# Kernel tuning notes

Hardware: AMD Instinct MI355X
Metric: run time of the kernel (lower is better)

## Reference

```python
import jax
import jax.numpy as jnp
from jax import lax


D_MODEL = 2048
BATCH = 1
SEQ = 8192
DEPTH = 2

CTX_LEN = 256
GRID_W = 64
Q_BLOCK = 128
ROPE_BASE = 10000.0
EPS = 1e-6
N_BRANCH = 4
BRANCH_W = 1024
CONV_W = 1024
CONV_K = 3
GQA_HEADS = 8
GQA_KV_HEADS = 2
GQA_GROUP = GQA_HEADS // GQA_KV_HEADS
GQA_HEAD_DIM = 128
GQA_KV_W = GQA_KV_HEADS * GQA_HEAD_DIM
MLA_HEADS = 8
MLA_Q_RANK = 512
MLA_KV_RANK = 512
MLA_NOPE = 128
MLA_ROPE = 64
MLA_V = 128
SGU_W = 1024
SGU_GROUPS = 8
SGU_CHUNK = 128
D_FF = 4 * D_MODEL

KV_COLS = 2 * GQA_KV_W + MLA_KV_RANK + MLA_ROPE
Q_COLS = GQA_HEADS * GQA_HEAD_DIM + MLA_Q_RANK
A_COLS = 3 * CONV_W
D_COLS = 2 * SGU_W
G_COLS = N_BRANCH * D_MODEL
IN_COLS = KV_COLS + Q_COLS + A_COLS + D_COLS + G_COLS
IN_SPLITS = (KV_COLS, KV_COLS + Q_COLS, KV_COLS + Q_COLS + A_COLS, KV_COLS + Q_COLS + A_COLS + D_COLS)
KV_SPLITS = (GQA_KV_W, 2 * GQA_KV_W, 2 * GQA_KV_W + MLA_KV_RANK)
Q_SPLITS = (GQA_HEADS * GQA_HEAD_DIM,)


def rms_norm(x, g):
    xf = x.astype(jnp.float32)
    y = xf * lax.rsqrt(jnp.mean(xf * xf, axis=-1, keepdims=True) + EPS)
    return (y * g.astype(jnp.float32)).astype(x.dtype)


def layer_norm(x, g, b):
    xf = x.astype(jnp.float32)
    mu = jnp.mean(xf, axis=-1, keepdims=True)
    xc = xf - mu
    y = xc * lax.rsqrt(jnp.mean(xc * xc, axis=-1, keepdims=True) + EPS)
    return (y * g.astype(jnp.float32) + b.astype(jnp.float32)).astype(x.dtype)


def modulate(x, g, shift, scale):
    return rms_norm(x, g) * (1 + scale) + shift


def adaln(cond, w, b):
    m = jax.nn.silu(cond) @ w + b
    if m.ndim == 2:
        m = m[:, None, :]
    return jnp.split(m, 6, axis=-1)


def axial_angles(n_tok, rot_dim):
    n_rows = n_tok // GRID_W
    row = jnp.repeat(jnp.arange(n_rows), GRID_W).astype(jnp.float32)
    col = jnp.tile(jnp.arange(GRID_W), n_rows).astype(jnp.float32)
    axis_dim = rot_dim // 2
    inv = ROPE_BASE ** (-jnp.arange(0, axis_dim, 2, dtype=jnp.float32) / axis_dim)
    return row[:, None] * inv, col[:, None] * inv


def rope_axis(x, ang):
    cos = jnp.cos(ang)[None, :, None, :].astype(x.dtype)
    sin = jnp.sin(ang)[None, :, None, :].astype(x.dtype)
    x1, x2 = jnp.split(x, 2, axis=-1)
    return jnp.concatenate([x1 * cos - x2 * sin, x1 * sin + x2 * cos], axis=-1)


def axial_rope(x, ang_row, ang_col):
    x_row, x_col = jnp.split(x, 2, axis=-1)
    return jnp.concatenate([rope_axis(x_row, ang_row), rope_axis(x_col, ang_col)], axis=-1)


def block_attention(q, k, v):
    B, S = q.shape[0], q.shape[1]
    n_blk = S // Q_BLOCK
    scale = q.shape[-1] ** -0.5
    qb = q.reshape((B, n_blk, Q_BLOCK) + q.shape[2:]).swapaxes(0, 1)

    def one_block(q_blk):
        s = jnp.einsum('bqhgd,bthd->bhgqt', q_blk, k).astype(jnp.float32) * scale
        p = jax.nn.softmax(s, axis=-1).astype(v.dtype)
        return jnp.einsum('bhgqt,bthe->bqhge', p, v)

    out = lax.map(one_block, qb)
    return out.swapaxes(0, 1).reshape((B, S) + out.shape[3:])


def short_conv(x, w):
    S = x.shape[1]
    pad = CONV_K // 2
    xp = jnp.pad(x, ((0, 0), (pad, pad), (0, 0)))
    out = xp[:, 0:S] * w[0]
    for tap in range(1, CONV_K):
        out = out + xp[:, tap:tap + S] * w[tap]
    return out


def spatial_gating(u, v, ln_g, ln_b, w_s, b_s):
    B, S, _ = v.shape
    n_chunk = S // SGU_CHUNK
    v = layer_norm(v, ln_g, ln_b)
    vc = v.reshape(B, n_chunk, SGU_CHUNK, SGU_GROUPS, SGU_W // SGU_GROUPS)
    mixed = jnp.einsum('gpq,bnqgc->bnpgc', w_s, vc) + b_s.T[:, :, None]
    return u * mixed.reshape(B, S, SGU_W)


def attn_kv(p_kv, lp, rope_b, rope_c):
    B, S, _ = p_kv.shape
    k_b, v_b, c_kv, k_r = jnp.split(p_kv, KV_SPLITS, axis=-1)
    k_b = rms_norm(k_b.reshape(B, S, GQA_KV_HEADS, GQA_HEAD_DIM), lp['k_norm_g'])
    v_b = v_b.reshape(B, S, GQA_KV_HEADS, GQA_HEAD_DIM)
    c_kv = rms_norm(c_kv, lp['mla_kv_norm_g'])
    kv = (c_kv @ lp['w_ukv']).reshape(B, S, MLA_HEADS, MLA_NOPE + MLA_V)
    k_nope, v_c = jnp.split(kv, (MLA_NOPE,), axis=-1)
    k_r = k_r[:, :, None, :]
    if rope_b is not None:
        k_b = axial_rope(k_b, *rope_b)
        k_r = axial_rope(k_r, *rope_c)
    k_c = jnp.concatenate([k_nope, jnp.broadcast_to(k_r, (B, S, MLA_HEADS, MLA_ROPE))], axis=-1)
    return k_b, v_b, k_c, v_c


def attn_q(p_q, lp, rope_b, rope_c):
    B, S, _ = p_q.shape
    q_b, c_q = jnp.split(p_q, Q_SPLITS, axis=-1)
    q_b = rms_norm(q_b.reshape(B, S, GQA_HEADS, GQA_HEAD_DIM), lp['q_norm_g'])
    c_q = rms_norm(c_q, lp['mla_q_norm_g'])
    q_c = (c_q @ lp['w_uq']).reshape(B, S, MLA_HEADS, MLA_NOPE + MLA_ROPE)
    q_nope, q_rope = jnp.split(q_c, (MLA_NOPE,), axis=-1)
    if rope_b is not None:
        q_b = axial_rope(q_b, *rope_b)
        q_rope = axial_rope(q_rope, *rope_c)
    q_b = q_b.reshape(B, S, GQA_KV_HEADS, GQA_GROUP, GQA_HEAD_DIM)
    q_c = jnp.concatenate([q_nope, q_rope], axis=-1)[:, :, :, None, :]
    return q_b, q_c


def token_mixer(h, lp, rope_b, rope_c, ctx_kv):
    B, S, _ = h.shape
    p = h @ lp['w_in']
    p_kv, p_q, p_a, p_d, p_g = jnp.split(p, IN_SPLITS, axis=-1)
    kv_self = attn_kv(p_kv, lp, rope_b, rope_c)
    if ctx_kv is None:
        k_b, v_b, k_c, v_c = kv_self
    else:
        k_b, v_b, k_c, v_c = [jnp.concatenate([kc, ks], axis=1) for kc, ks in zip(ctx_kv, kv_self)]
    q_b, q_c = attn_q(p_q, lp, rope_b, rope_c)
    y_b = block_attention(q_b, k_b, v_b).reshape(B, S, BRANCH_W)
    y_c = block_attention(q_c, k_c, v_c).reshape(B, S, BRANCH_W)
    gate_b, gate_c, x_a = jnp.split(p_a, 3, axis=-1)
    y_a = gate_b * short_conv(gate_c * x_a, lp['conv_w'])
    u, v = jnp.split(jax.nn.gelu(p_d), 2, axis=-1)
    y_d = spatial_gating(u, v, lp['sgu_ln_g'], lp['sgu_ln_b'], lp['sgu_w_s'], lp['sgu_b_s'])
    gates = jax.nn.sigmoid(p_g + lp['b_gate']).reshape(B, S, N_BRANCH, D_MODEL)
    ys = jnp.stack([y_a, y_b, y_c, y_d], axis=2)
    branch = jnp.einsum('bsie,ied->bsid', ys, lp['w_branch'])
    merged = jnp.sum(gates * branch, axis=2)
    return merged @ lp['w_out'], kv_self


def ffn(h, w1, w2):
    return jnp.square(jax.nn.relu(h @ w1)) @ w2


def setup_inputs(seed: int = 0) -> dict:
    key = jax.random.key(seed)
    ks = jax.random.split(key, 26)

    def nrm(i, shape, scale):
        return jax.random.normal(ks[i], shape, jnp.float32) * scale

    def gain(i, shape):
        return 1.0 + 0.02 * jax.random.normal(ks[i], shape, jnp.float32)

    L = DEPTH
    return {
        'x': nrm(0, (BATCH, SEQ, D_MODEL), 1.0),
        'c': nrm(1, (BATCH, D_MODEL), 1.0),
        'ctx': nrm(2, (BATCH, CTX_LEN, D_MODEL), 1.0),
        'c_ctx': nrm(3, (D_MODEL,), 1.0),
        'w_ada': nrm(4, (L, D_MODEL, 6 * D_MODEL), D_MODEL ** -0.5),
        'b_ada': nrm(5, (L, 6 * D_MODEL), 0.02),
        'norm_mix_g': gain(6, (L, D_MODEL)),
        'w_in': nrm(7, (L, D_MODEL, IN_COLS), D_MODEL ** -0.5),
        'b_gate': nrm(8, (L, G_COLS), 0.02),
        'conv_w': nrm(9, (L, CONV_K, CONV_W), CONV_K ** -0.5),
        'q_norm_g': gain(10, (L, GQA_HEAD_DIM)),
        'k_norm_g': gain(11, (L, GQA_HEAD_DIM)),
        'mla_q_norm_g': gain(12, (L, MLA_Q_RANK)),
        'mla_kv_norm_g': gain(13, (L, MLA_KV_RANK)),
        'w_uq': nrm(14, (L, MLA_Q_RANK, MLA_HEADS * (MLA_NOPE + MLA_ROPE)), MLA_Q_RANK ** -0.5),
        'w_ukv': nrm(15, (L, MLA_KV_RANK, MLA_HEADS * (MLA_NOPE + MLA_V)), MLA_KV_RANK ** -0.5),
        'sgu_ln_g': gain(16, (L, SGU_W)),
        'sgu_ln_b': nrm(17, (L, SGU_W), 0.02),
        'sgu_w_s': nrm(18, (L, SGU_GROUPS, SGU_CHUNK, SGU_CHUNK), SGU_CHUNK ** -0.5),
        'sgu_b_s': nrm(19, (L, SGU_GROUPS, SGU_CHUNK), 0.02),
        'w_branch': nrm(20, (L, N_BRANCH, BRANCH_W, D_MODEL), BRANCH_W ** -0.5),
        'w_out': nrm(21, (L, D_MODEL, D_MODEL), D_MODEL ** -0.5),
        'norm_ffn_g': gain(22, (L, D_MODEL)),
        'w_ff1': nrm(23, (L, D_MODEL, D_FF), D_MODEL ** -0.5),
        'w_ff2': nrm(24, (L, D_FF, D_MODEL), D_FF ** -0.5),
        'final_norm_g': gain(25, (D_MODEL,)),
    }


def reference(x, c, ctx, c_ctx, w_ada, b_ada, norm_mix_g, w_in, b_gate, conv_w, q_norm_g, k_norm_g,
              mla_q_norm_g, mla_kv_norm_g, w_uq, w_ukv, sgu_ln_g, sgu_ln_b, sgu_w_s, sgu_b_s,
              w_branch, w_out, norm_ffn_g, w_ff1, w_ff2, final_norm_g):
    S = x.shape[1]
    rope_b = axial_angles(S, GQA_HEAD_DIM)
    rope_c = axial_angles(S, MLA_ROPE)
    z = ctx
    for l in range(DEPTH):
        lp = {
            'w_in': w_in[l], 'b_gate': b_gate[l], 'conv_w': conv_w[l],
            'q_norm_g': q_norm_g[l], 'k_norm_g': k_norm_g[l],
            'mla_q_norm_g': mla_q_norm_g[l], 'mla_kv_norm_g': mla_kv_norm_g[l],
            'w_uq': w_uq[l], 'w_ukv': w_ukv[l],
            'sgu_ln_g': sgu_ln_g[l], 'sgu_ln_b': sgu_ln_b[l], 'sgu_w_s': sgu_w_s[l], 'sgu_b_s': sgu_b_s[l],
            'w_branch': w_branch[l], 'w_out': w_out[l],
        }
        sh1, sc1, g1, sh2, sc2, g2 = adaln(c, w_ada[l], b_ada[l])
        csh1, csc1, cg1, csh2, csc2, cg2 = adaln(c_ctx, w_ada[l], b_ada[l])
        hz = modulate(z, norm_mix_g[l], csh1, csc1)
        last = l == DEPTH - 1
        if last:
            ctx_kv = attn_kv(hz @ w_in[l][:, :KV_COLS], lp, None, None)
        else:
            mz, ctx_kv = token_mixer(hz, lp, None, None, None)
        hx = modulate(x, norm_mix_g[l], sh1, sc1)
        mx, _ = token_mixer(hx, lp, rope_b, rope_c, ctx_kv)
        x = x + g1 * mx
        x = x + g2 * ffn(modulate(x, norm_ffn_g[l], sh2, sc2), w_ff1[l], w_ff2[l])
        if not last:
            z = z + cg1 * mz
            z = z + cg2 * ffn(modulate(z, norm_ffn_g[l], csh2, csc2), w_ff1[l], w_ff2[l])
    return rms_norm(x, final_norm_g)
```

## Files before the change

### kernel.hip

```cpp
#include <hip/hip_runtime.h>
#include <hip/hip_cooperative_groups.h>
#include <cstdio>
#include <cstdint>
namespace cg = cooperative_groups;
#ifndef PHM
#define PHM 0xFFFF
#endif
#ifndef REP_F
#define REP_F 1
#endif
#ifndef REP_B
#define REP_B 1
#endif
#ifndef REP_J
#define REP_J 1
#endif
#ifndef REP_P0
#define REP_P0 1
#endif
#ifndef REP_SYNC
#define REP_SYNC 1
#endif
#ifndef REP_EW
#define REP_EW 1
#endif
#ifndef EN192
#define EN192 1
#endif
#ifndef EN128
#define EN128 1
#endif

#define LAS __attribute__((address_space(3)))
typedef unsigned short bf16_t;
typedef short bf16x8 __attribute__((ext_vector_type(8)));
typedef short s16x4 __attribute__((ext_vector_type(4)));
typedef float f32x4 __attribute__((ext_vector_type(4)));
typedef float f32x16 __attribute__((ext_vector_type(16)));
typedef unsigned u32x4 __attribute__((ext_vector_type(4)));
// ... 96 lines not shown
        int L = i * G + c;
        if (L < n0) { u.z = 0; u.pm = L % nM0; u.pn = L / nM0; return true; }
        L -= n0; if (L >= n1) return false;
        u.z = 1; u.pm = L % nM1; u.pn = L / nM1; return true;
    }
    __device__ __forceinline__ int nt(const Unit&) const { return K / BK; }
    __device__ __forceinline__ const char* aptr(const Unit& u) const { return (const char*)(u.z ? A1 : A0) + (size_t)u.pm * BM * K * 2; }
    __device__ __forceinline__ const char* bptr(const Unit& u) const { return (const char*)(u.z ? B1 : B0) + (size_t)u.pn * BM * K * 2; }
};

__device__ __forceinline__ float gelu_tanh(float x) { const float t = 1.5957691216057308f * (x + 0.044715f * x * x * x); return x / (1.f + __expf(-t)); }
__device__ __forceinline__ float sigmoidf(float x) { return 1.f / (1.f + __expf(-x)); }

struct EpiAct {
    static constexpr bool PERM = true;
    bf16_t* O0; int ld0; bf16_t* O1; int ld1; const float* bias; int bias_col0; int gelu_lo, sig_lo; int fixed_act;
    __device__ __forceinline__ void operator()(const f32x4 (&acc)[2][2][4][2], const Unit& u, int wr, int wc, int fr, int fq) const {
        bf16_t* base = u.z ? O1 : O0; const int ldc = u.z ? ld1 : ld0;
        const int act = fixed_act >= 0 ? fixed_act : (u.pn >= sig_lo ? 2 : (u.pn >= gelu_lo ? 1 : 0));
        const int row0 = u.pm * BM + wr * 64 + fr, col0 = u.pn * BM + wc * 32 + 8 * fq;
#pragma unroll
        for (int bj = 0; bj < 2; ++bj) {
            f32x4 b0 = (f32x4){0.f, 0.f, 0.f, 0.f}, b1 = b0;
            if (act == 2) { b0 = *(const f32x4*)(bias + (col0 + bj * HALF - bias_col0)); b1 = *(const f32x4*)(bias + (col0 + bj * HALF - bias_col0 + 4)); }
#pragma unroll
            for (int ai = 0; ai < 2; ++ai)
#pragma unroll
                for (int m = 0; m < 4; ++m) {
                    f32x4 v0 = acc[ai][bj][m][0], v1 = acc[ai][bj][m][1];
                    if (act == 1) {
#pragma unroll
                        for (int j = 0; j < 4; ++j) { v0[j] = gelu_tanh(v0[j]); v1[j] = gelu_tanh(v1[j]); }
                    } else if (act == 2) {
#pragma unroll
                        for (int j = 0; j < 4; ++j) { v0[j] = sigmoidf(v0[j] + b0[j]); v1[j] = sigmoidf(v1[j] + b1[j]); }
                    } else if (act == 3) {
#pragma unroll
                        for (int j = 0; j < 4; ++j) { float a = fmaxf(v0[j], 0.f), b = fmaxf(v1[j], 0.f); v0[j] = a * a; v1[j] = b * b; }
                    }
                    u32x4 w; w.x = cvt_pk_bf16(v0[0], v0[1]); w.y = cvt_pk_bf16(v0[2], v0[3]); w.z = cvt_pk_bf16(v1[0], v1[1]); w.w = cvt_pk_bf16(v1[2], v1[3]);
                    *(u32x4*)(base + (size_t)(row0 + ai * HALF + m * 16) * ldc + col0 + bj * HALF) = w;
                }
        }
    }
};
struct EpiGate {
    static constexpr bool PERM = true;
    const bf16_t* P; float* MRG; bf16_t* MG;
    __device__ __forceinline__ void operator()(const f32x4 (&acc)[2][2][4][2], const Unit& u, int wr, int wc, int fr, int fq) const {
        const int row0 = u.pm * BM + wr * 64 + fr, col0 = u.pn * BM + wc * 32 + 8 * fq; const int z = u.z;
#pragma unroll
        for (int ai = 0; ai < 2; ++ai)
#pragma unroll
            for (int m = 0; m < 4; ++m) {
                const size_t row = (size_t)(row0 + ai * HALF + m * 16);
#pragma unroll
                for (int bj = 0; bj < 2; ++bj) {
                    const int col = col0 + bj * HALF;
                    const bf16x8 g = *(const bf16x8*)(P + row * NINP + P_G + z * DM + col);
                    f32x4 v0 = acc[ai][bj][m][0], v1 = acc[ai][bj][m][1];
#pragma unroll
                    for (int j = 0; j < 4; ++j) { v0[j] *= bf2f_s(g[j]); v1[j] *= bf2f_s(g[4 + j]); }
                    float* mp = MRG + row * DM + col;
                    if (z > 0) { v0 += *(const f32x4*)mp; v1 += *(const f32x4*)(mp + 4); }
                    if (z < 3) { *(f32x4*)mp = v0; *(f32x4*)(mp + 4) = v1; }
                    else { u32x4 w; w.x = cvt_pk_bf16(v0[0], v0[1]); w.y = cvt_pk_bf16(v0[2], v0[3]); w.z = cvt_pk_bf16(v1[0], v1[1]); w.w = cvt_pk_bf16(v1[2], v1[3]);
                           *(u32x4*)(MG + row * DM + col) = w; }
                }
            }
    }
};
struct EpiRes {
    static constexpr bool PERM = false;
    const float* basex; const float* basez; float* out; const float* gx; const float* gz; int zpm; float* slab;
    __device__ __forceinline__ void operator()(const f32x4 (&acc)[2][2][4][2], const Unit& u, int wr, int wc, int fr, int fq) const {
        if (u.z) {
            float* o = slab + (size_t)(u.z - 1) * BM * DM; const int col0 = u.pn * BM + wc * 32 + 4 * fq;
#pragma unroll
            for (int bj = 0; bj < 2; ++bj)
#pragma unroll
                for (int n = 0; n < 2; ++n)
#pragma unroll
                    for (int ai = 0; ai < 2; ++ai)
#pragma unroll
                        for (int m = 0; m < 4; ++m) *(f32x4*)(o + (size_t)(ai * HALF + wr * 64 + m * 16 + fr) * DM + col0 + bj * HALF + n * 16) = acc[ai][bj][m][n];
            return;
        }
        const bool isz = (u.pm == zpm);
        const float* base = isz ? basez : basex + (size_t)u.pm * BM * DM; const float* gv = isz ? gz : gx;
        float* o = out + (size_t)u.pm * BM * DM;
// ... 93 lines not shown
            PG8_STAGE(PG8_SB(0, 1), b2 + hstep, voffB);
            PG8_WAIT_V(6); PG8_BAR; PG8_MMA(1, 1, At, B1); PG8_BAR;
            PG8_LDB(B0, 1, 0); PG8_SCHED; PG8_LDA(At, 1, 0); PG8_STAGE(PG8_SA(0, 1), a2 + hstep, voffA);
            PG8_WAIT_L(8); PG8_BAR; PG8_WAIT_L(0); PG8_MMA(0, 0, At, B0); PG8_BAR; PG8_SCHED;
            PG8_LDB(B1, 1, 1); PG8_STAGE(PG8_SB(1, 0), b3, voffB);
            PG8_BAR; PG8_WAIT_L(0); PG8_MMA(0, 1, At, B1); PG8_BAR;
            PG8_LDA(At, 1, 1); PG8_STAGE(PG8_SA(1, 0), a3, voffA);
            PG8_BAR; PG8_WAIT_L(0); PG8_MMA(1, 0, At, B0); PG8_BAR; PG8_SCHED;
            PG8_STAGE(PG8_SB(1, 1), b3 + hstep, voffB);
            PG8_WAIT_V(6); PG8_BAR; PG8_MMA(1, 1, At, B1); PG8_BAR;
            }
        }
        if constexpr (ALIGN_EPI) { if (wr == 0) PG8_BAR; }
        E(acc, cur, wr, wc, fr, fq);
        if (!has_next) break;
#pragma unroll
        for (int a = 0; a < 2; ++a)
#pragma unroll
            for (int b = 0; b < 2; ++b)
#pragma unroll
                for (int m = 0; m < 4; ++m)
#pragma unroll
                    for (int n = 0; n < 2; ++n) acc[a][b][m][n] = (f32x4){0.f, 0.f, 0.f, 0.f};
        cur = nxt; cA = nA; cB = nB; ++ui; nt = S.nt(cur);
        if constexpr (ALIGN_EPI) { if (wr == 1) PG8_BAR; }
    }
    PG8_WAIT_V(0);
    if constexpr (!ALIGN_EPI) { if (wr == 0) PG8_BAR; }
    PG8_BAR;
#undef PG8_SA
#undef PG8_SB
#undef PG8_STAGE
#undef PG8_LDA
#undef PG8_LDB
#undef PG8_MMA
#undef PG8_WAIT_V
#undef PG8_WAIT_L
#undef PG8_BAR
// ... 35 lines not shown
  float ps = 0;
#pragma unroll
  for (int r = 0; r < 16; ++r) ps += p0[r];
#pragma unroll
  for (int r = 0; r < 16; ++r) ps += p1[r];
  { auto rr = __builtin_amdgcn_permlane32_swap(__float_as_uint(ps), __float_as_uint(ps), false, false);
    ps = __uint_as_float(rr[0]) + __uint_as_float(rr[1]); }
  l_reg = l_reg * alpha + ps;
#define PK4(P, BASE, OUT) do { unsigned a0 = cvtpk(P[BASE + 0], P[BASE + 1]), a1 = cvtpk(P[BASE + 2], P[BASE + 3]);   \
    unsigned b0 = cvtpk(P[BASE + 4], P[BASE + 5]), b1 = cvtpk(P[BASE + 6], P[BASE + 7]);                              \
    auto r0 = __builtin_amdgcn_permlane32_swap(a0, b0, false, false); auto r1 = __builtin_amdgcn_permlane32_swap(a1, b1, false, false); \
    u32x4 w = {r0[0], r1[0], r0[1], r1[1]}; OUT = *reinterpret_cast<bf16x8*>(&w); } while (0)
  PK4(p0, 0, pa0); PK4(p0, 8, pa1); PK4(p1, 0, pa2); PK4(p1, 8, pa3);
#undef PK4
}
template <int DQ> __device__ __forceinline__ int kswz(int row, int colB) { return row * (DQ * 2) + (colB ^ ((row & 7) << 4)); }
template <int DQ> __device__ __forceinline__ void qkt(f32x16& p0, f32x16& p1, const char* Ks, const bf16x8* qr, const char* qx, const int (&kb)[4]) {
  p0 = f32x16{}; p1 = f32x16{};
#pragma unroll
  for (int d0 = 0; d0 < DQ / 16; ++d0) {
    bf16x8 b0 = *reinterpret_cast<const bf16x8*>(Ks + kb[d0 & 3] + (d0 >> 2) * 128);
    bf16x8 b1 = *reinterpret_cast<const bf16x8*>(Ks + kb[d0 & 3] + (d0 >> 2) * 128 + 32 * DQ * 2);
    bf16x8 q; if (d0 < 8) q = qr[d0]; else q = *reinterpret_cast<const bf16x8*>(qx + (d0 - 8) * 1024);
    p0 = __builtin_amdgcn_mfma_f32_32x32x16_bf16(b0, q, p0, 0, 0, 0);
    p1 = __builtin_amdgcn_mfma_f32_32x32x16_bf16(b1, q, p1, 0, 0, 0); }
}
__device__ __forceinline__ int v_st(int k, int c) { const int kk = (k & ~0xC) | ((k & 4) << 1) | ((k & 8) >> 1); return ((kk >> 3) * 4 + (c >> 5)) * 512 + ((kk & 7) * 32 + (c & 31)) * 2; }
__device__ __forceinline__ int v_rd_base(int lane) { return ((lane & 3) << 3) | (((lane >> 2) & 3) << 6) | (((lane >> 4) & 1) << 5) | (((lane >> 5) & 1) << 8); }
constexpr int v_rd_off(int d0, int ks, int half) { return d0 * 512 + ks * 4096 + half * 2048; }
template <int OFF> __device__ __forceinline__ s16x4 tr_read(int vb) {
  s16x4 r; asm volatile("ds_read_b64_tr_b16 %0, %1 offset:%2" : "=&v"(r) : "v"(vb), "i"(OFF) : "memory"); return r;
}
template <int D0> __device__ __forceinline__ void pv_one(f32x16& od, int vb, bf16x8 pa0, bf16x8 pa1, bf16x8 pa2, bf16x8 pa3) {
  const s16x4 l0 = tr_read<v_rd_off(D0, 0, 0)>(vb), h0 = tr_read<v_rd_off(D0, 0, 1)>(vb), l1 = tr_read<v_rd_off(D0, 1, 0)>(vb), h1 = tr_read<v_rd_off(D0, 1, 1)>(vb);
  const s16x4 l2 = tr_read<v_rd_off(D0, 2, 0)>(vb), h2 = tr_read<v_rd_off(D0, 2, 1)>(vb), l3 = tr_read<v_rd_off(D0, 3, 0)>(vb), h3 = tr_read<v_rd_off(D0, 3, 1)>(vb);
  asm volatile("s_waitcnt lgkmcnt(0)" ::: "memory"); SBAR();
#define PK(L, H) (bf16x8){L[0], L[1], L[2], L[3], H[0], H[1], H[2], H[3]}
  od = __builtin_amdgcn_mfma_f32_32x32x16_bf16(pa0, PK(l0, h0), od, 0, 0, 0);
  od = __builtin_amdgcn_mfma_f32_32x32x16_bf16(pa1, PK(l1, h1), od, 0, 0, 0);
  od = __builtin_amdgcn_mfma_f32_32x32x16_bf16(pa2, PK(l2, h2), od, 0, 0, 0);
  od = __builtin_amdgcn_mfma_f32_32x32x16_bf16(pa3, PK(l3, h3), od, 0, 0, 0);
#undef PK
}
__device__ __forceinline__ void pv_d0(f32x16* o, int vb, bf16x8 pa0, bf16x8 pa1, bf16x8 pa2, bf16x8 pa3) {
  pv_one<0>(o[0], vb, pa0, pa1, pa2, pa3); pv_one<1>(o[1], vb, pa0, pa1, pa2, pa3); pv_one<2>(o[2], vb, pa0, pa1, pa2, pa3); pv_one<3>(o[3], vb, pa0, pa1, pa2, pa3);
}

template <int DQ, int ldq, int ldk0, int ldk1, int ldv, int ldo>
__device__ __forceinline__ void attn_body(const bf16_t* __restrict__ Qb, const bf16_t* __restrict__ K0, const bf16_t* __restrict__ K1,
                                          const bf16_t* __restrict__ Vh, bf16_t* __restrict__ Ob, int seq, char* lds, bool ropeq, int qpos0, const float2* __restrict__ tabC) {
  constexpr size_t SHM_K = KVBLK * DQ * 2;
  int tid_ = threadIdx.x; asm volatile("" : "+v"(tid_));
  const int tid = tid_, wid = tid >> 6, lane = tid & 63, r32 = lane & 31, hi = lane >> 5;
  char* V_lds = lds; char* K_lds = lds + 2 * SHM_V;
  float* ws = (float*)(lds + 2 * SHM_V + 2 * SHM_K) + wid * 64; float* li_l = ws; float* al_l = ws + 32;
  float m_reg = -1e30f, l_reg = 0; f32x16 o[4] = {}; bf16x8 qr[8];
  const bf16_t* Qw = Qb + (long)(wid * QBLK + r32) * ldq + hi * 8;
#pragma unroll
  for (int d0 = 0; d0 < 8; ++d0) qr[d0] = *reinterpret_cast<const bf16x8*>(Qw + d0 * 16);
  char* qx = lds + 2 * SHM_V + 2 * SHM_K + 2048 + wid * 4096 + lane * 16;
  if constexpr (DQ == 192) {
    const int t = qpos0 + wid * QBLK + r32;
#pragma unroll
    for (int ax = 0; ax < 2; ++ax) {
      const int pos = ax ? (t & 63) : (t >> 6); const float2* tb = tabC + pos * 16 + hi * 8;
      bf16x8 a = *reinterpret_cast<const bf16x8*>(Qw + (8 + 2 * ax) * 16), b = *reinterpret_cast<const bf16x8*>(Qw + (9 + 2 * ax) * 16);
      if (ropeq) {
#pragma unroll
        for (int j = 0; j < 8; ++j) { const float2 cs = tb[j]; const float x1 = bf2f_s(a[j]), x2 = bf2f_s(b[j]);
          a[j] = (short)f2bf(x1 * cs.x - x2 * cs.y); b[j] = (short)f2bf(x1 * cs.y + x2 * cs.x); }
      }
      *reinterpret_cast<bf16x8*>(qx + (2 * ax) * 1024) = a; *reinterpret_cast<bf16x8*>(qx + (2 * ax + 1) * 1024) = b;
    }
  }
  int kb[4];
#pragma unroll
  for (int m = 0; m < 4; ++m) kb[m] = kswz<DQ>(r32, m * 32 + hi * 16);
  const int sr = tid >> 4, sc = (tid & 15) * 8, vst0 = v_st(sr, sc), vst1 = v_st(32 + sr, sc);
  const int sr2 = tid >> 3, sc2 = (tid & 7) * 8;
  const int vb0 = (int)(uintptr_t)V_lds + v_rd_base(lane);
  struct { bf16x8 vs0, vs1, ks0, ks1, ks2; } sr_[1];
#define SLOAD(i, k0) do { sr_[i].vs0 = *(const bf16x8*)(&Vh[(long)((k0) + sr) * ldv + sc]); sr_[i].vs1 = *(const bf16x8*)(&Vh[(long)((k0) + 32 + sr) * ldv + sc]); \
    sr_[i].ks0 = *(const bf16x8*)(&K0[(long)((k0) + sr) * ldk0 + sc]); sr_[i].ks1 = *(const bf16x8*)(&K0[(long)((k0) + 32 + sr) * ldk0 + sc]); \
    if constexpr (DQ == 192) sr_[i].ks2 = *(const bf16x8*)(&K1[(long)((k0) + sr2) * ldk1 + sc2]); } while (0)
#define SWRITE(b, i) do { *(bf16x8*)(V_lds + (b) * SHM_V + vst0) = sr_[i].vs0;          \
    *(bf16x8*)(V_lds + (b) * SHM_V + vst1) = sr_[i].vs1; int kc = sc * 2;               \
    *(bf16x8*)(K_lds + (b) * SHM_K + kswz<DQ>(sr, kc)) = sr_[i].ks0;                       \
    *(bf16x8*)(K_lds + (b) * SHM_K + kswz<DQ>(32 + sr, kc)) = sr_[i].ks1;                  \
    if constexpr (DQ == 192) *(bf16x8*)(K_lds + (b) * SHM_K + kswz<DQ>(sr2, 256 + sc2 * 2)) = sr_[i].ks2; } while (0)
#define SWAIT() asm volatile("s_waitcnt vmcnt(0)" ::: "memory")
#define RESC(a) do { if (__any((a) < 1.f)) { if (hi == 0) al_l[r32] = (a); asm volatile("s_waitcnt lgkmcnt(0)" ::: "memory"); \
    _Pragma("unroll") for (int d = 0; d < 4; ++d) _Pragma("unroll") for (int r = 0; r < 16; ++r) o[d][r] *= al_l[crow(r, hi)]; } } while (0)
// ... 112 lines not shown
    f32x4 v[16];
#pragma unroll
    for (int i = 0; i < 16; ++i) v[i] = *(const f32x4*)(W + (size_t)(k0 + 4 * i + lr) * N + n0 + lc);
#pragma unroll
    for (int i = 0; i < 16; ++i) { LAS float* d = scr + (4 * i + lr) * 65 + lc; d[0] = v[i][0]; d[1] = v[i][1]; d[2] = v[i][2]; d[3] = v[i][3]; }
    asm volatile("s_waitcnt lgkmcnt(0)" ::: "memory");
    const int c = lane & 7; const int roff = (padmode && n0 >= 1088) ? 192 : 0;
#pragma unroll
    for (int j = 0; j < 8; ++j) { const int n = (lane >> 3) + 8 * j; const LAS float* s = scr + (8 * c) * 65 + n;
        u32x4 o; o.x = pk2(s[0 * 65], s[1 * 65]); o.y = pk2(s[2 * 65], s[3 * 65]); o.z = pk2(s[4 * 65], s[5 * 65]); o.w = pk2(s[6 * 65], s[7 * 65]);
        *(u32x4*)(WT + (size_t)(roff + n0 + n) * K + k0 + 8 * c) = o; }
    asm volatile("s_waitcnt lgkmcnt(0)" ::: "memory");
}

typedef const Params __attribute__((address_space(4))) KParams;
__global__ void __launch_bounds__(NTHR, 2) mega_fwd(Params p_arg) {
    extern __shared__ __attribute__((aligned(16))) unsigned char lds_raw[];
    cg::grid_group grid = cg::this_grid();
    LAS unsigned char* lds = (LAS unsigned char*)lds_raw;
    const int tid0 = threadIdx.x, wave = __builtin_amdgcn_readfirstlane(tid0 >> 6);
    const int G = gridDim.x;
#define PHASE_IDS() int tid = tid0; asm volatile("" : "+v"(tid)); const int lane = tid & 63; (void)lane
    const int NGW = G * NWAVES;
#define WS_PTRS() KParams* pk_ = (KParams*)__builtin_amdgcn_kernarg_segment_ptr(); asm volatile("" : "+s"(pk_)); KParams& p = *pk_;   \
    unsigned char* ws = p.ws; asm volatile("" : "+s"(ws)); int bx_ = blockIdx.x; asm volatile("" : "+s"(bx_)); const int bx = bx_, gw = bx * NWAVES + wave; (void)gw; \
    float* MOD = (float*)(ws + WS_MOD); float2* tabB = (float2*)(ws + WS_TABB); float2* tabC = (float2*)(ws + WS_TABC); float2* stats = (float2*)(ws + WS_STATS); \
    bf16_t* H = (bf16_t*)(ws + WS_H); bf16_t* P = (bf16_t*)(ws + WS_P); bf16_t* U = (bf16_t*)(ws + WS_P); \
    bf16_t* KB = (bf16_t*)(ws + WS_KB); bf16_t* KR = (bf16_t*)(ws + WS_KR); bf16_t* QB = (bf16_t*)(ws + WS_QB); \
    bf16_t* CKVN = (bf16_t*)(ws + WS_CKVN); bf16_t* CQN = (bf16_t*)(ws + WS_CQN); bf16_t* QC = (bf16_t*)(ws + WS_QC); bf16_t* KVU = (bf16_t*)(ws + WS_KVU); \
    bf16_t* YS = (bf16_t*)(ws + WS_YS); float* MRG = (float*)(ws + WS_MRG); bf16_t* MG = (bf16_t*)(ws + WS_MG); float* XS = (float*)(ws + WS_XS); float* ZSLAB = (float*)(ws + WS_ZSLAB); \
// ... 42 lines not shown
            const int pos = idx / 48, j = idx % 48;
            if (j < 32) { const float inv = powf(10000.0f, -(float)(2 * j) / 64.0f); const float ang = (float)pos * inv; tabB[pos * 32 + j] = make_float2(cosf(ang), sinf(ang)); }
            else { const int i = j - 32; const float inv = powf(10000.0f, -(float)(2 * i) / 32.0f); const float ang = (float)pos * inv; tabC[pos * 16 + i] = make_float2(cosf(ang), sinf(ang)); }
        }
#endif
#if (PHM & 16384)
        for (int idx = bx * NTHR + tid; idx < 2 * 131072 / 4; idx += G * NTHR) {
            const int l = idx / 32768, r = idx % 32768; const f32x4 v = *(const f32x4*)(p.in[I_SWS] + (size_t)idx * 4);
            u32x2 o; o.x = pk2(v[0], v[1]); o.y = pk2(v[2], v[3]);
            *(u32x2*)((bf16_t*)(ws + WS_W0 + l * W_LSTRIDE + WO_SG) + (size_t)r * 4) = o;
        }
#endif
        __syncthreads();
#if (PHM & 32768)
        LAS float* scr = (LAS float*)(lds + wave * 16640);
        constexpr int PER_L = 7968 + 192 + 256 + 2048 + 1024 + 4096 + 4096;
        for (int it = gw; it < 2 * PER_L; it += NGW) {
            const int l = it / PER_L; int r = it % PER_L; unsigned char* wl = ws + WS_W0 + l * W_LSTRIDE;
            if (r < 7968) { transpose_item(p.in[I_WIN] + (size_t)l * DM * NIN, DM, NIN, (bf16_t*)(wl + WO_IN), true, scr, r, lane); continue; } r -= 7968;
            if (r < 192) { transpose_item(p.in[I_WUQ] + (size_t)l * 512 * 1536, 512, 1536, (bf16_t*)(wl + WO_UQ), false, scr, r, lane); continue; } r -= 192;
            if (r < 256) { transpose_item(p.in[I_WUKV] + (size_t)l * 512 * 2048, 512, 2048, (bf16_t*)(wl + WO_UKV), false, scr, r, lane); continue; } r -= 256;
            if (r < 2048) { const int br = r >> 9; transpose_item(p.in[I_WBR] + (size_t)(l * 4 + br) * 1024 * DM, 1024, DM, (bf16_t*)(wl + WO_BR) + (size_t)br * DM * 1024, false, scr, r & 511, lane); continue; } r -= 2048;
            if (r < 1024) { transpose_item(p.in[I_WOUT] + (size_t)l * DM * DM, DM, DM, (bf16_t*)(wl + WO_OUT), false, scr, r, lane); continue; } r -= 1024;
            if (r < 4096) { transpose_item(p.in[I_WFF1] + (size_t)l * DM * DFF, DM, DFF, (bf16_t*)(wl + WO_F1), false, scr, r, lane); continue; } r -= 4096;
            transpose_item(p.in[I_WFF2] + (size_t)l * DFF * DM, DFF, DM, (bf16_t*)(wl + WO_F2), false, scr, r, lane);
        }
#endif
    }
    #endif
        grid.sync();
        const XcdBarrier xb = xcd_barrier_post((unsigned*)(p_arg.ws + WS_BAR), (volatile LAS unsigned*)(lds + LDS_BARST));

    for (int l = 0; l < 2; ++l) {
        const bool l0 = (l == 0);
        const int TQ = l0 ? TALL : SEQ;
        const int nMq = TQ / 256;

#if (PHM & 2)
        {
        WS_PTRS(); LAYER_PTRS();
        PHASE_IDS();
// ... 17 lines not shown
#pragma unroll
                for (int j = 0; j < 8; ++j) { const int c = (lane + 64 * j) * 4; const f32x4 g = *(const f32x4*)(gmix + c), sh = *(const f32x4*)(md + c), sc = *(const f32x4*)(md + 2048 + c);
                    f32x4 h = (v[j] * r * g) * (sc + 1.f) + sh; u32x2 o; o.x = pk2(h[0], h[1]); o.y = pk2(h[2], h[3]); *(u32x2*)(H + (size_t)row * DM + c) = o; }
            }
        }
        #endif
        for (int rs_ = 0; rs_ < REP_SYNC; ++rs_) xcd_barrier(xb);

#if (PHM & 4)
        {
        WS_PTRS(); LAYER_PTRS();
            pg8::SchedWide S{H, Win_t, DM, nMq, NINP / 256, nMq * (NINP / 256), 32, l0 ? 0 : 5, G, bx};
            pg8::EpiAct E{P, NINP, P, NINP, p.in[I_BGATE] + (size_t)l * 8192, P_G, P_U / 256, P_G / 256, -1};
            int nrep = REP_B; asm volatile("" : "+s"(nrep));
            for (int rep = 0; rep < nrep; ++rep) pg8::gemm_phase<pg8::EpiAct, pg8::SchedWide, true, true>(lds, DM, S, E);
        }
        #endif
        for (int rs_ = 0; rs_ < REP_SYNC; ++rs_) xcd_barrier(xb);

#if (PHM & 8)
        {
        WS_PTRS(); LAYER_PTRS();
        PHASE_IDS();
            const float* kng = p.in[I_KNG] + l * 128; const float* qng = p.in[I_QNG] + l * 128;
            const float* mqg = p.in[I_MQNG] + l * 512; const float* mkg = p.in[I_MKVNG] + l * 512; const float* cw = p.in[I_CONVW] + (size_t)l * 3 * 1024;
            for (int rew_ = 0; rew_ < REP_EW; ++rew_)
            for (int t = gw; t < TALL; t += NGW) {
                const bool isz = t >= SEQ, full = l0 || !isz; const bf16_t* pr = P + (size_t)t * NINP;
                const int li = lane & 31, hh = lane >> 5;
                const float2 csr = tabB[(t >> 6) * 32 + li], csc = tabB[(t & 63) * 32 + li];
// ... 46 lines not shown
#pragma unroll
                      for (int j = 0; j < 16; ++j) { const float d = f[j] - mean; q += d * d; }
                      const float rstd = rsqrtf(wave_sum(q) * (1.f / 1024.f) + EPS);
                      if (lane == 0) stats[t] = make_float2(mean, rstd); }
                }
            }
        }
        #endif
        for (int rs_ = 0; rs_ < REP_SYNC; ++rs_) xcd_barrier(xb);

#if (PHM & 16)
        {
        WS_PTRS(); LAYER_PTRS();
            pg8::SchedDual S{CQN, Wuq_t, CKVN, Wukv_t, 512, nMq, nMq * 6, TALL / 256, (TALL / 256) * 8, G, bx};
            pg8::EpiAct E{QC, 1536, KVU, 2048, nullptr, 0, 1 << 30, 1 << 30, 0};
            pg8::gemm_phase<pg8::EpiAct, pg8::SchedDual, true, true>(lds, 512, S, E);
            __syncthreads();
        PHASE_IDS();
            const float* lng = p.in[I_SLNG] + l * 1024; const float* lnb = p.in[I_SLNB] + l * 1024; const float* bs = p.in[I_SBS] + l * 1024;
            LAS bf16_t* VnT = (LAS bf16_t*)lds;
            const int r32 = lane & 31, hi = lane >> 5;
            for (int rew_ = 0; rew_ < REP_EW; ++rew_)
            for (int item = bx; item < (TQ / 128) * 8; item += G) {
                const int ch = item >> 3, g = item & 7, t0 = ch * 128;
                { const int q = tid >> 2, cs = (tid & 3) * 32; const float2 st = stats[t0 + q]; const bf16_t* src = P + (size_t)(t0 + q) * NINP + P_V + g * 128 + cs;
#pragma unroll
                  for (int k4 = 0; k4 < 4; ++k4) { const bf16x8 v = *(const bf16x8*)(src + k4 * 8);
#pragma unroll
                    for (int j = 0; j < 8; ++j) { const int c = cs + k4 * 8 + j; const float f = (bf2f_s(v[j]) - st.x) * st.y * lng[g * 128 + c] + lnb[g * 128 + c]; VnT[c * 136 + q] = (bf16_t)f2bf(f); } } }
                __syncthreads();
                const int pb = wave >> 1, cb0 = (wave & 1) * 2;
// ... 5 lines not shown
                    acc0 = __builtin_amdgcn_mfma_f32_32x32x16_bf16(a, b0, acc0, 0, 0, 0); acc1 = __builtin_amdgcn_mfma_f32_32x32x16_bf16(a, b1, acc1, 0, 0, 0); }
#pragma unroll
                for (int r = 0; r < 16; ++r) { const int pp = pb * 32 + att::crow(r, hi); const int t = t0 + pp; const float bias = bs[g * 128 + pp];
                    const int c0 = g * 128 + cb0 * 32 + r32; const bf16_t* up = P + (size_t)t * NINP + P_U; bf16_t* yp = YS + 3 * YS_STRIDE + (size_t)t * 1024;
                    yp[c0] = (bf16_t)f2bf(bf2f(up[c0]) * (acc0[r] + bias)); yp[c0 + 32] = (bf16_t)f2bf(bf2f(up[c0 + 32]) * (acc1[r] + bias)); }
                __syncthreads();
            }
        }
        #endif
        for (int rs_ = 0; rs_ < REP_SYNC; ++rs_) xcd_barrier(xb);

#if (PHM & 32)
        {
        WS_PTRS(); LAYER_PTRS();
            const int h = bx & 7, qb = bx >> 3;
            const int nun = (l0 && bx < 8) ? 2 : 1;
            int nrepF = REP_F; asm volatile("" : "+s"(nrepF));
#if EN192
            for (int ui = 0; ui < nun * nrepF; ++ui) {
                const bool zu = (ui % nun) == 1; const size_t r0 = zu ? (size_t)SEQ : (size_t)qb * 256; const size_t k0 = zu ? (size_t)SEQ : 0; const int seq = zu ? CTXL : TALL;
                att::attn_body<192, 1536, 2048, 64, 2048, 1024>(QC + r0 * 1536 + h * 192, KVU + k0 * 2048 + h * 256, KR + k0 * 64, KVU + k0 * 2048 + h * 256 + 128,
                                    YS + 2 * YS_STRIDE + r0 * 1024 + h * 128, seq, (char*)lds_raw, !zu, (int)r0, tabC);
            }
#endif
#if EN128
            for (int ui = 0; ui < nun * nrepF; ++ui) {
                const bool zu = (ui % nun) == 1; const size_t r0 = zu ? (size_t)SEQ : (size_t)qb * 256; const size_t k0 = zu ? (size_t)SEQ : 0; const int seq = zu ? CTXL : TALL;
                att::attn_body<128, 1024, 256, 64, NINP, 1024>(QB + r0 * 1024 + h * 128, KB + k0 * 256 + (h >> 2) * 128, nullptr, P + k0 * NINP + P_VB + (h >> 2) * 128,
                                    YS + 1 * YS_STRIDE + r0 * 1024 + h * 128, seq, (char*)lds_raw, false, 0, tabC);
            }
#endif
        }
        #endif
        for (int rs_ = 0; rs_ < REP_SYNC; ++rs_) xcd_barrier(xb);

#if (PHM & 64)
        {
        WS_PTRS(); LAYER_PTRS();
            pg8::SchedBranch S{YS, Wbr_t, 1024, nMq, nMq * 8, G, bx, YS_STRIDE, (size_t)DM * 1024};
            pg8::EpiGate E{P, MRG, MG};
            pg8::gemm_phase<pg8::EpiGate, pg8::SchedBranch, true, true>(lds, 1024, S, E);
        }
        #endif
        for (int rs_ = 0; rs_ < REP_SYNC; ++rs_) xcd_barrier(xb);

#if (PHM & 128)
        {
        WS_PTRS(); LAYER_PTRS();
            pg8::SchedNarrowZ S{MG, Wout_t, DM, 32, 256, G, bx, l0 ? 8 * 8 : 0, 256};
            pg8::EpiRes E{xsrc, zsrc, XS, modx + 2 * 2048, modz + 2 * 2048, 32, ZSLAB};
            pg8::gemm_phase<pg8::EpiRes, pg8::SchedNarrowZ, true, true>(lds, DM, S, E);
        }
        #endif
        for (int rs_ = 0; rs_ < REP_SYNC; ++rs_) xcd_barrier(xb);

#if (PHM & 256)
// ... 19 lines not shown
#pragma unroll
                for (int j = 0; j < 8; ++j) { const int c = (lane + 64 * j) * 4; const f32x4 g = *(const f32x4*)(gffn + c), sh = *(const f32x4*)(md + 3 * 2048 + c), sc = *(const f32x4*)(md + 4 * 2048 + c);
                    f32x4 h = (v[j] * r * g) * (sc + 1.f) + sh; u32x2 o; o.x = pk2(h[0], h[1]); o.y = pk2(h[2], h[3]); *(u32x2*)(H + (size_t)row * DM + c) = o; }
            }
        }
        #endif
        for (int rs_ = 0; rs_ < REP_SYNC; ++rs_) xcd_barrier(xb);

#if (PHM & 512)
        {
        WS_PTRS(); LAYER_PTRS();
            pg8::SchedWide S{H, W1_t, DM, nMq, DFF / 256, nMq * (DFF / 256), 0, 0, G, bx};
            pg8::EpiAct E{U, DFF, U, DFF, nullptr, 0, 1 << 30, 1 << 30, 3};
            int nrep = REP_J; asm volatile("" : "+s"(nrep));
            for (int rep = 0; rep < nrep; ++rep) pg8::gemm_phase<pg8::EpiAct, pg8::SchedWide, true, true>(lds, DM, S, E);
        }
        #endif
        for (int rs_ = 0; rs_ < REP_SYNC; ++rs_) xcd_barrier(xb);

#if (PHM & 1024)
        {
        WS_PTRS(); LAYER_PTRS();
            pg8::SchedNarrowZ S{U, W2_t, DFF, 32, 256, G, bx, l0 ? 8 * 16 : 0, 512};
            pg8::EpiRes E{XS, XS + (size_t)SEQ * DM, XS, modx + 5 * 2048, modz + 5 * 2048, 32, ZSLAB};
            pg8::gemm_phase<pg8::EpiRes, pg8::SchedNarrowZ, true, true>(lds, DFF, S, E);
        }
        #endif
        for (int rs_ = 0; rs_ < REP_SYNC; ++rs_) xcd_barrier(xb);
    }

// ... 37 lines not shown
```

Baseline: 4.938 ms.

## Overlap weight transposes with GEMM phases, accumulate gated branches in registers

```diff
diff --git a/kernel.hip b/kernel.hip
--- a/kernel.hip
+++ b/kernel.hip
@@ -23,6 +23,12 @@
 #endif
 #ifndef REP_EW
 #define REP_EW 1
+#endif
+#ifndef REP_G
+#define REP_G 1
+#endif
+#ifndef REP_D
+#define REP_D 1
 #endif
 #ifndef EN192
 #define EN192 1
@@ -149,8 +155,9 @@
 
 struct EpiAct {
     static constexpr bool PERM = true;
+    __device__ __forceinline__ bool zero_after(const Unit&) const { return true; }
     bf16_t* O0; int ld0; bf16_t* O1; int ld1; const float* bias; int bias_col0; int gelu_lo, sig_lo; int fixed_act;
-    __device__ __forceinline__ void operator()(const f32x4 (&acc)[2][2][4][2], const Unit& u, int wr, int wc, int fr, int fq) const {
+    __device__ __forceinline__ void operator()(f32x4 (&acc)[2][2][4][2], const Unit& u, int wr, int wc, int fr, int fq) const {
         bf16_t* base = u.z ? O1 : O0; const int ldc = u.z ? ld1 : ld0;
         const int act = fixed_act >= 0 ? fixed_act : (u.pn >= sig_lo ? 2 : (u.pn >= gelu_lo ? 1 : 0));
         const int row0 = u.pm * BM + wr * 64 + fr, col0 = u.pn * BM + wc * 32 + 8 * fq;
@@ -181,34 +188,46 @@
 };
 struct EpiGate {
     static constexpr bool PERM = true;
-    const bf16_t* P; float* MRG; bf16_t* MG;
-    __device__ __forceinline__ void operator()(const f32x4 (&acc)[2][2][4][2], const Unit& u, int wr, int wc, int fr, int fq) const {
+    const bf16_t* P; bf16_t* MG;
+    __device__ __forceinline__ bool zero_after(const Unit& u) const { return u.z == 3; }
+    __device__ __forceinline__ void operator()(f32x4 (&acc)[2][2][4][2], const Unit& u, int wr, int wc, int fr, int fq) const {
         const int row0 = u.pm * BM + wr * 64 + fr, col0 = u.pn * BM + wc * 32 + 8 * fq; const int z = u.z;
-#pragma unroll
-        for (int ai = 0; ai < 2; ++ai)
-#pragma unroll
-            for (int m = 0; m < 4; ++m) {
-                const size_t row = (size_t)(row0 + ai * HALF + m * 16);
+        const bf16_t* gbase = P + (size_t)row0 * NINP + P_G + z * DM + col0;
+#pragma unroll
+        for (int ai = 0; ai < 2; ++ai) {
+            bf16x8 g[4][2], gn[4][2];
+#pragma unroll
+            for (int m = 0; m < 4; ++m)
 #pragma unroll
                 for (int bj = 0; bj < 2; ++bj) {
-                    const int col = col0 + bj * HALF;
-                    const bf16x8 g = *(const bf16x8*)(P + row * NINP + P_G + z * DM + col);
-                    f32x4 v0 = acc[ai][bj][m][0], v1 = acc[ai][bj][m][1];
-#pragma unroll
-                    for (int j = 0; j < 4; ++j) { v0[j] *= bf2f_s(g[j]); v1[j] *= bf2f_s(g[4 + j]); }
-                    float* mp = MRG + row * DM + col;
-                    if (z > 0) { v0 += *(const f32x4*)mp; v1 += *(const f32x4*)(mp + 4); }
-                    if (z < 3) { *(f32x4*)mp = v0; *(f32x4*)(mp + 4) = v1; }
-                    else { u32x4 w; w.x = cvt_pk_bf16(v0[0], v0[1]); w.y = cvt_pk_bf16(v0[2], v0[3]); w.z = cvt_pk_bf16(v1[0], v1[1]); w.w = cvt_pk_bf16(v1[2], v1[3]);
-                           *(u32x4*)(MG + row * DM + col) = w; }
+                    const bf16_t* gp = gbase + (size_t)(ai * HALF + m * 16) * NINP + bj * HALF;
+                    g[m][bj] = *(const bf16x8*)gp; gn[m][bj] = *(const bf16x8*)(gp + (z < 3 ? DM : 0)); }
+            asm volatile("" ::: "memory");
+#pragma unroll
+            for (int m = 0; m < 4; ++m)
+#pragma unroll
+                for (int bj = 0; bj < 2; ++bj) {
+                    if (z < 3) {
+#pragma unroll
+                        for (int j = 0; j < 4; ++j) {
+                            acc[ai][bj][m][0][j] *= fmaxf(bf2f_s(g[m][bj][j]), 1e-18f) * __builtin_amdgcn_rcpf(fmaxf(bf2f_s(gn[m][bj][j]), 1e-18f));
+                            acc[ai][bj][m][1][j] *= fmaxf(bf2f_s(g[m][bj][4 + j]), 1e-18f) * __builtin_amdgcn_rcpf(fmaxf(bf2f_s(gn[m][bj][4 + j]), 1e-18f)); }
+                    } else {
+                        f32x4 v0 = acc[ai][bj][m][0], v1 = acc[ai][bj][m][1];
+#pragma unroll
+                        for (int j = 0; j < 4; ++j) { v0[j] *= fmaxf(bf2f_s(g[m][bj][j]), 1e-18f); v1[j] *= fmaxf(bf2f_s(g[m][bj][4 + j]), 1e-18f); }
+                        u32x4 w; w.x = cvt_pk_bf16(v0[0], v0[1]); w.y = cvt_pk_bf16(v0[2], v0[3]); w.z = cvt_pk_bf16(v1[0], v1[1]); w.w = cvt_pk_bf16(v1[2], v1[3]);
+                        *(u32x4*)(MG + (size_t)(row0 + ai * HALF + m * 16) * DM + col0 + bj * HALF) = w;
+                    }
                 }
-            }
+        }
     }
 };
 struct EpiRes {
     static constexpr bool PERM = false;
+    __device__ __forceinline__ bool zero_after(const Unit&) const { return true; }
     const float* basex; const float* basez; float* out; const float* gx; const float* gz; int zpm; float* slab;
-    __device__ __forceinline__ void operator()(const f32x4 (&acc)[2][2][4][2], const Unit& u, int wr, int wc, int fr, int fq) const {
+    __device__ __forceinline__ void operator()(f32x4 (&acc)[2][2][4][2], const Unit& u, int wr, int wc, int fr, int fq) const {
         if (u.z) {
             float* o = slab + (size_t)(u.z - 1) * BM * DM; const int col0 = u.pn * BM + wc * 32 + 4 * fq;
 #pragma unroll
@@ -332,6 +351,7 @@
         if constexpr (ALIGN_EPI) { if (wr == 0) PG8_BAR; }
         E(acc, cur, wr, wc, fr, fq);
         if (!has_next) break;
+        if (E.zero_after(cur)) {
 #pragma unroll
         for (int a = 0; a < 2; ++a)
 #pragma unroll
@@ -340,6 +360,7 @@
                 for (int m = 0; m < 4; ++m)
 #pragma unroll
                     for (int n = 0; n < 2; ++n) acc[a][b][m][n] = (f32x4){0.f, 0.f, 0.f, 0.f};
+        }
         cur = nxt; cA = nA; cB = nB; ++ui; nt = S.nt(cur);
         if constexpr (ALIGN_EPI) { if (wr == 1) PG8_BAR; }
     }
@@ -405,13 +426,13 @@
   PK4(p0, 0, pa0); PK4(p0, 8, pa1); PK4(p1, 0, pa2); PK4(p1, 8, pa3);
 #undef PK4
 }
-template <int DQ> __device__ __forceinline__ int kswz(int row, int colB) { return row * (DQ * 2) + (colB ^ ((row & 7) << 4)); }
-template <int DQ> __device__ __forceinline__ void qkt(f32x16& p0, f32x16& p1, const char* Ks, const bf16x8* qr, const char* qx, const int (&kb)[4]) {
+template <int DQ> __device__ __forceinline__ int kswz(int row, int colB) { return row * (DQ * 2 + 16) + colB; }
+template <int DQ> __device__ __forceinline__ void qkt(f32x16& p0, f32x16& p1, const char* Ks, const bf16x8* qr, const char* qx, const int kb) {
   p0 = f32x16{}; p1 = f32x16{};
 #pragma unroll
   for (int d0 = 0; d0 < DQ / 16; ++d0) {
-    bf16x8 b0 = *reinterpret_cast<const bf16x8*>(Ks + kb[d0 & 3] + (d0 >> 2) * 128);
-    bf16x8 b1 = *reinterpret_cast<const bf16x8*>(Ks + kb[d0 & 3] + (d0 >> 2) * 128 + 32 * DQ * 2);
+    bf16x8 b0 = *reinterpret_cast<const bf16x8*>(Ks + kb + d0 * 32);
+    bf16x8 b1 = *reinterpret_cast<const bf16x8*>(Ks + kb + d0 * 32 + 32 * (DQ * 2 + 16));
     bf16x8 q; if (d0 < 8) q = qr[d0]; else q = *reinterpret_cast<const bf16x8*>(qx + (d0 - 8) * 1024);
     p0 = __builtin_amdgcn_mfma_f32_32x32x16_bf16(b0, q, p0, 0, 0, 0);
     p1 = __builtin_amdgcn_mfma_f32_32x32x16_bf16(b1, q, p1, 0, 0, 0); }
@@ -440,7 +461,7 @@
 template <int DQ, int ldq, int ldk0, int ldk1, int ldv, int ldo>
 __device__ __forceinline__ void attn_body(const bf16_t* __restrict__ Qb, const bf16_t* __restrict__ K0, const bf16_t* __restrict__ K1,
                                           const bf16_t* __restrict__ Vh, bf16_t* __restrict__ Ob, int seq, char* lds, bool ropeq, int qpos0, const float2* __restrict__ tabC) {
-  constexpr size_t SHM_K = KVBLK * DQ * 2;
+  constexpr size_t SHM_K = KVBLK * (DQ * 2 + 16);
   int tid_ = threadIdx.x; asm volatile("" : "+v"(tid_));
   const int tid = tid_, wid = tid >> 6, lane = tid & 63, r32 = lane & 31, hi = lane >> 5;
   char* V_lds = lds; char* K_lds = lds + 2 * SHM_V;
@@ -464,9 +485,7 @@
       *reinterpret_cast<bf16x8*>(qx + (2 * ax) * 1024) = a; *reinterpret_cast<bf16x8*>(qx + (2 * ax + 1) * 1024) = b;
     }
   }
-  int kb[4];
-#pragma unroll
-  for (int m = 0; m < 4; ++m) kb[m] = kswz<DQ>(r32, m * 32 + hi * 16);
+  const int kb = kswz<DQ>(r32, hi * 16);
   const int sr = tid >> 4, sc = (tid & 15) * 8, vst0 = v_st(sr, sc), vst1 = v_st(32 + sr, sc);
   const int sr2 = tid >> 3, sc2 = (tid & 7) * 8;
   const int vb0 = (int)(uintptr_t)V_lds + v_rd_base(lane);
@@ -609,6 +628,18 @@
 }
 
 typedef const Params __attribute__((address_space(4))) KParams;
+constexpr int TR_PER_L = 7968 + 192 + 256 + 2048 + 1024 + 4096 + 4096;
+constexpr int TR_FIRST = 7968 + 192 + 256, TR_FF2 = TR_PER_L - 4096;
+__device__ __forceinline__ void transpose_layer_item(KParams& p, unsigned char* ws, int l, int r, LAS float* scr, int lane) {
+    unsigned char* wl = ws + WS_W0 + l * W_LSTRIDE;
+    if (r < 7968) { transpose_item(p.in[I_WIN] + (size_t)l * DM * NIN, DM, NIN, (bf16_t*)(wl + WO_IN), true, scr, r, lane); return; } r -= 7968;
+    if (r < 192) { transpose_item(p.in[I_WUQ] + (size_t)l * 512 * 1536, 512, 1536, (bf16_t*)(wl + WO_UQ), false, scr, r, lane); return; } r -= 192;
+    if (r < 256) { transpose_item(p.in[I_WUKV] + (size_t)l * 512 * 2048, 512, 2048, (bf16_t*)(wl + WO_UKV), false, scr, r, lane); return; } r -= 256;
+    if (r < 2048) { const int br = r >> 9; transpose_item(p.in[I_WBR] + (size_t)(l * 4 + br) * 1024 * DM, 1024, DM, (bf16_t*)(wl + WO_BR) + (size_t)br * DM * 1024, false, scr, r & 511, lane); return; } r -= 2048;
+    if (r < 1024) { transpose_item(p.in[I_WOUT] + (size_t)l * DM * DM, DM, DM, (bf16_t*)(wl + WO_OUT), false, scr, r, lane); return; } r -= 1024;
+    if (r < 4096) { transpose_item(p.in[I_WFF1] + (size_t)l * DM * DFF, DM, DFF, (bf16_t*)(wl + WO_F1), false, scr, r, lane); return; } r -= 4096;
+    transpose_item(p.in[I_WFF2] + (size_t)l * DFF * DM, DFF, DM, (bf16_t*)(wl + WO_F2), false, scr, r, lane);
+}
 __global__ void __launch_bounds__(NTHR, 2) mega_fwd(Params p_arg) {
     extern __shared__ __attribute__((aligned(16))) unsigned char lds_raw[];
     cg::grid_group grid = cg::this_grid();
@@ -681,17 +712,7 @@
         __syncthreads();
 #if (PHM & 32768)
         LAS float* scr = (LAS float*)(lds + wave * 16640);
-        constexpr int PER_L = 7968 + 192 + 256 + 2048 + 1024 + 4096 + 4096;
-        for (int it = gw; it < 2 * PER_L; it += NGW) {
-            const int l = it / PER_L; int r = it % PER_L; unsigned char* wl = ws + WS_W0 + l * W_LSTRIDE;
-            if (r < 7968) { transpose_item(p.in[I_WIN] + (size_t)l * DM * NIN, DM, NIN, (bf16_t*)(wl + WO_IN), true, scr, r, lane); continue; } r -= 7968;
-            if (r < 192) { transpose_item(p.in[I_WUQ] + (size_t)l * 512 * 1536, 512, 1536, (bf16_t*)(wl + WO_UQ), false, scr, r, lane); continue; } r -= 192;
-            if (r < 256) { transpose_item(p.in[I_WUKV] + (size_t)l * 512 * 2048, 512, 2048, (bf16_t*)(wl + WO_UKV), false, scr, r, lane); continue; } r -= 256;
-            if (r < 2048) { const int br = r >> 9; transpose_item(p.in[I_WBR] + (size_t)(l * 4 + br) * 1024 * DM, 1024, DM, (bf16_t*)(wl + WO_BR) + (size_t)br * DM * 1024, false, scr, r & 511, lane); continue; } r -= 2048;
-            if (r < 1024) { transpose_item(p.in[I_WOUT] + (size_t)l * DM * DM, DM, DM, (bf16_t*)(wl + WO_OUT), false, scr, r, lane); continue; } r -= 1024;
-            if (r < 4096) { transpose_item(p.in[I_WFF1] + (size_t)l * DM * DFF, DM, DFF, (bf16_t*)(wl + WO_F1), false, scr, r, lane); continue; } r -= 4096;
-            transpose_item(p.in[I_WFF2] + (size_t)l * DFF * DM, DFF, DM, (bf16_t*)(wl + WO_F2), false, scr, r, lane);
-        }
+        for (int it = gw; it < TR_FIRST; it += NGW) transpose_layer_item(p, ws, 0, it, scr, lane);
 #endif
     }
     #endif
@@ -739,6 +760,11 @@
             pg8::EpiAct E{P, NINP, P, NINP, p.in[I_BGATE] + (size_t)l * 8192, P_G, P_U / 256, P_G / 256, -1};
             int nrep = REP_B; asm volatile("" : "+s"(nrep));
             for (int rep = 0; rep < nrep; ++rep) pg8::gemm_phase<pg8::EpiAct, pg8::SchedWide, true, true>(lds, DM, S, E);
+            if (l0 && bx >= 31) {
+                PHASE_IDS();
+                LAS float* scr = (LAS float*)(lds + wave * 16640);
+                for (int it = TR_FIRST + (bx - 31) * NWAVES + wave; it < TR_FF2; it += 225 * NWAVES) transpose_layer_item(p, ws, 0, it, scr, lane);
+            }
         }
         #endif
         for (int rs_ = 0; rs_ < REP_SYNC; ++rs_) xcd_barrier(xb);
@@ -815,7 +841,8 @@
         WS_PTRS(); LAYER_PTRS();
             pg8::SchedDual S{CQN, Wuq_t, CKVN, Wukv_t, 512, nMq, nMq * 6, TALL / 256, (TALL / 256) * 8, G, bx};
             pg8::EpiAct E{QC, 1536, KVU, 2048, nullptr, 0, 1 << 30, 1 << 30, 0};
-            pg8::gemm_phase<pg8::EpiAct, pg8::SchedDual, true, true>(lds, 512, S, E);
+            int nrepd = REP_D; asm volatile("" : "+s"(nrepd));
+            for (int rep = 0; rep < nrepd; ++rep) pg8::gemm_phase<pg8::EpiAct, pg8::SchedDual, true, true>(lds, 512, S, E);
             __syncthreads();
         PHASE_IDS();
             const float* lng = p.in[I_SLNG] + l * 1024; const float* lnb = p.in[I_SLNB] + l * 1024; const float* bs = p.in[I_SBS] + l * 1024;
@@ -851,18 +878,19 @@
         {
         WS_PTRS(); LAYER_PTRS();
             const int h = bx & 7, qb = bx >> 3;
-            const int nun = (l0 && bx < 8) ? 2 : 1;
+            const int nun = 1;
+            const bool zmla = l0 && bx < 8, zgqa = l0 && bx >= 8 && bx < 16;
             int nrepF = REP_F; asm volatile("" : "+s"(nrepF));
 #if EN192
-            for (int ui = 0; ui < nun * nrepF; ++ui) {
-                const bool zu = (ui % nun) == 1; const size_t r0 = zu ? (size_t)SEQ : (size_t)qb * 256; const size_t k0 = zu ? (size_t)SEQ : 0; const int seq = zu ? CTXL : TALL;
+            for (int ui = 0; ui < (zmla ? 2 : 1) * nrepF; ++ui) {
+                const bool zu = zmla && (ui & 1); const size_t r0 = zu ? (size_t)SEQ : (size_t)qb * 256; const size_t k0 = zu ? (size_t)SEQ : 0; const int seq = zu ? CTXL : TALL;
                 att::attn_body<192, 1536, 2048, 64, 2048, 1024>(QC + r0 * 1536 + h * 192, KVU + k0 * 2048 + h * 256, KR + k0 * 64, KVU + k0 * 2048 + h * 256 + 128,
                                     YS + 2 * YS_STRIDE + r0 * 1024 + h * 128, seq, (char*)lds_raw, !zu, (int)r0, tabC);
             }
 #endif
 #if EN128
-            for (int ui = 0; ui < nun * nrepF; ++ui) {
-                const bool zu = (ui % nun) == 1; const size_t r0 = zu ? (size_t)SEQ : (size_t)qb * 256; const size_t k0 = zu ? (size_t)SEQ : 0; const int seq = zu ? CTXL : TALL;
+            for (int ui = 0; ui < (zgqa ? 2 : 1) * nrepF; ++ui) {
+                const bool zu = zgqa && (ui & 1); const size_t r0 = zu ? (size_t)SEQ : (size_t)qb * 256; const size_t k0 = zu ? (size_t)SEQ : 0; const int seq = zu ? CTXL : TALL;
                 att::attn_body<128, 1024, 256, 64, NINP, 1024>(QB + r0 * 1024 + h * 128, KB + k0 * 256 + (h >> 2) * 128, nullptr, P + k0 * NINP + P_VB + (h >> 2) * 128,
                                     YS + 1 * YS_STRIDE + r0 * 1024 + h * 128, seq, (char*)lds_raw, false, 0, tabC);
             }
@@ -875,8 +903,14 @@
         {
         WS_PTRS(); LAYER_PTRS();
             pg8::SchedBranch S{YS, Wbr_t, 1024, nMq, nMq * 8, G, bx, YS_STRIDE, (size_t)DM * 1024};
-            pg8::EpiGate E{P, MRG, MG};
-            pg8::gemm_phase<pg8::EpiGate, pg8::SchedBranch, true, true>(lds, 1024, S, E);
+            pg8::EpiGate E{P, MG};
+            int nrep = REP_G; asm volatile("" : "+s"(nrep));
+            for (int rep = 0; rep < nrep; ++rep) pg8::gemm_phase<pg8::EpiGate, pg8::SchedBranch, true, true>(lds, 1024, S, E);
+            if (l0 && bx >= 8) {
+                PHASE_IDS();
+                LAS float* scr = (LAS float*)(lds + wave * 16640);
+                for (int it = (bx - 8) * NWAVES + wave; it < TR_PER_L; it += 248 * NWAVES) transpose_layer_item(p, ws, 1, it, scr, lane);
+            }
         }
         #endif
         for (int rs_ = 0; rs_ < REP_SYNC; ++rs_) xcd_barrier(xb);
@@ -926,6 +960,11 @@
             pg8::EpiAct E{U, DFF, U, DFF, nullptr, 0, 1 << 30, 1 << 30, 3};
             int nrep = REP_J; asm volatile("" : "+s"(nrep));
             for (int rep = 0; rep < nrep; ++rep) pg8::gemm_phase<pg8::EpiAct, pg8::SchedWide, true, true>(lds, DM, S, E);
+            if (l0 && bx >= 32) {
+                PHASE_IDS();
+                LAS float* scr = (LAS float*)(lds + wave * 16640);
+                for (int it = TR_FF2 + (bx - 32) * NWAVES + wave; it < TR_PER_L; it += 224 * NWAVES) transpose_layer_item(p, ws, 0, it, scr, lane);
+            }
         }
         #endif
         for (int rs_ = 0; rs_ < REP_SYNC; ++rs_) xcd_barrier(xb);
```

Result: faster. 4.716 ms (-4.5%).
